# Kernel optimization log

Measured on AMD Instinct MI355X. Metric: run time of the kernel, lower is better.

Reference implementation:

```python
import math
import jax, jax.numpy as jnp
from jax import lax

D_MODEL = 2048
BATCH = 4
SEQ = 4096
DEPTH = 4

GRID_W = 64
CTX_LEN = 256
HEAD_DIM = 128
W_GDN = D_MODEL // 4
W_GQA = D_MODEL // 2
W_LRU = D_MODEL - W_GDN - W_GQA
GDN_HEADS = W_GDN // HEAD_DIM
GDN_CHUNK = 64
GDN_CONV = 4
GQA_Q_HEADS = W_GQA // HEAD_DIM
GQA_KV_HEADS = GQA_Q_HEADS // 4
Q_BLOCK = 128
ROPE_THETA = 10000.0
LRU_BLOCKS = 8
LRU_BLOCK = W_LRU // LRU_BLOCKS
LRU_CONV = 4
LRU_C = 8.0
FFN_DIM = ((8 * D_MODEL // 3 + 127) // 128) * 128
FFN_CONV = 3
N_MOD = 6
EPS = 1e-6
IN_SPLITS = (3 * W_GDN, W_GDN, GDN_HEADS, GDN_HEADS, GDN_HEADS, GDN_HEADS,
             W_GQA, GQA_KV_HEADS * HEAD_DIM, GQA_KV_HEADS * HEAD_DIM, W_LRU, W_LRU)
IN_COLS = 4 * W_GDN + 4 * GDN_HEADS + W_GQA + 2 * GQA_KV_HEADS * HEAD_DIM + 2 * W_LRU


def rmsnorm(x, g):
    xf = x.astype(jnp.float32)
    y = xf * lax.rsqrt(jnp.mean(xf * xf, axis=-1, keepdims=True) + EPS)
    return y.astype(x.dtype) * g


def l2norm(x):
    xf = x.astype(jnp.float32)
    return (xf * lax.rsqrt(jnp.sum(xf * xf, axis=-1, keepdims=True) + EPS)).astype(x.dtype)


def modulate(h, shift, scale):
    return h * (1 + scale) + shift


def adaln(cond, w, b):
    return jax.nn.silu(cond) @ w + b


def depthwise_conv(x, w, pad_left):
    width, t = w.shape[0], x.shape[1]
    xp = jnp.pad(x, ((0, 0), (pad_left, width - 1 - pad_left), (0, 0)))
    y = xp[:, 0:t] * w[0]
    for j in range(1, width):
        y = y + xp[:, j:j + t] * w[j]
    return y


def identity(t):
    return t


def reverse(t):
    return jnp.flip(t, axis=1)


def split_columns(p):
    bounds, acc = [], 0
    for s in IN_SPLITS[:-1]:
        acc += s
        bounds.append(acc)
    return jnp.split(p, bounds, axis=-1)


def axial_rope_tables(n_tokens):
    rows = n_tokens // GRID_W
    row = jnp.repeat(jnp.arange(rows, dtype=jnp.float32), GRID_W)
    col = jnp.tile(jnp.arange(GRID_W, dtype=jnp.float32), rows)
    axis_dim = HEAD_DIM // 2
    inv_freq = ROPE_THETA ** (-jnp.arange(0, axis_dim, 2, dtype=jnp.float32) / axis_dim)
    ang = jnp.concatenate([row[:, None] * inv_freq, col[:, None] * inv_freq], axis=-1)
    return jnp.cos(ang), jnp.sin(ang)


def apply_axial_rope(x, cos, sin):
    b, t, h, d = x.shape
    xr = x.reshape(b, t, h, 2, 2, d // 4)
    x1, x2 = xr[..., 0, :], xr[..., 1, :]
    c = cos.reshape(t, 1, 2, d // 4)
    s = sin.reshape(t, 1, 2, d // 4)
    out = jnp.stack([x1 * c - x2 * s, x2 * c + x1 * s], axis=-2)
    return out.reshape(b, t, h, d).astype(x.dtype)


def gated_delta_chunked(q, k, v, log_a, beta, s0):
    b, t, h, dk = q.shape
    dv = v.shape[-1]
    n = t // GDN_CHUNK

    def chunks(z):
        z = z.astype(jnp.float32).reshape(b, n, GDN_CHUNK, h, *z.shape[3:])
        return jnp.moveaxis(z, (1, 3), (0, 2))

    qc, kc, vc = chunks(q), chunks(k), chunks(v)
    la, bt = chunks(log_a), chunks(beta)
    g = jnp.cumsum(la, axis=-1)
    idx = jnp.arange(GDN_CHUNK)
    incl = idx[:, None] >= idx[None, :]
    strict = idx[:, None] > idx[None, :]
    dmask = jnp.exp(jnp.where(incl, g[..., :, None] - g[..., None, :], -jnp.inf))
    kb = kc * bt[..., None]
    lower = jnp.einsum('nbhcd,nbhsd->nbhcs', kb, kc) * jnp.where(strict, dmask, 0.0)
    lhs = lower + jnp.eye(GDN_CHUNK, dtype=jnp.float32)
    rhs = jnp.concatenate([vc * bt[..., None], kb * jnp.exp(g)[..., None]], axis=-1)
    sol = lax.linalg.triangular_solve(lhs, rhs, left_side=True, lower=True, unit_diagonal=True)
    u, w = sol[..., :dv], sol[..., dv:]
    attn = jnp.einsum('nbhcd,nbhsd->nbhcs', qc, kc) * dmask
    q_dec = qc * jnp.exp(g)[..., None]
    g_last = g[..., -1]
    k_dec = kc * jnp.exp(g_last[..., None] - g)[..., None]

    def step(s, xs):
        u_i, w_i, q_i, a_i, k_i, gl_i = xs
        v_new = u_i - jnp.einsum('bhcd,bhde->bhce', w_i, s)
        o_i = jnp.einsum('bhcd,bhde->bhce', q_i, s) + jnp.einsum('bhcs,bhse->bhce', a_i, v_new)
        s = s * jnp.exp(gl_i)[..., None, None] + jnp.einsum('bhcd,bhce->bhde', k_i, v_new)
        return s, o_i

    s_final, o = lax.scan(step, s0.astype(jnp.float32), (u, w, q_dec, attn, k_dec, g_last))
    o = jnp.moveaxis(o, (0, 2), (1, 3)).reshape(b, t, h, dv)
    return o.astype(v.dtype), s_final


def gdn_stream(parts, conv_w, a_log, dt_bias):
    qkv, z, b_f, b_b, a_f, a_b = parts
    b, t, _ = qkv.shape
    qkv = jax.nn.silu(depthwise_conv(qkv, conv_w, GDN_CONV // 2))
    q, k, v = jnp.split(qkv, 3, axis=-1)
    q = l2norm(q.reshape(b, t, GDN_HEADS, HEAD_DIM)) * (HEAD_DIM ** -0.5)
    k = l2norm(k.reshape(b, t, GDN_HEADS, HEAD_DIM))
    v = v.reshape(b, t, GDN_HEADS, HEAD_DIM)
    a_log = a_log.astype(jnp.float32)
    dt_bias = dt_bias.astype(jnp.float32)
    dirs = []
    for d, (a_raw, b_raw) in enumerate(((a_f, b_f), (a_b, b_b))):
        log_a = -jnp.exp(a_log[d]) * jax.nn.softplus(a_raw.astype(jnp.float32) + dt_bias[d])
        dirs.append((log_a, jax.nn.sigmoid(b_raw.astype(jnp.float32))))
    return q, k, v, z, dirs


def gated_rmsnorm(o, z, g):
    b, t, h, dv = o.shape
    y = rmsnorm(o, g) * jax.nn.silu(z.reshape(b, t, h, dv))
    return y.reshape(b, t, h * dv)


def gdn_mixer(parts_l, parts_c, conv_w, a_log, dt_bias, norm_g, ctx_out):
    ql, kl, vl, zl, dl = gdn_stream(parts_l, conv_w, a_log, dt_bias)
    qc, kc, vc, zc, dc = gdn_stream(parts_c, conv_w, a_log, dt_bias)
    s0 = jnp.zeros((qc.shape[0], GDN_HEADS, HEAD_DIM, HEAD_DIM), jnp.float32)
    outs_l, outs_c = [], []
    for d, f in enumerate((identity, reverse)):
        (la_c, bt_c), (la_l, bt_l) = dc[d], dl[d]
        oc, sc = gated_delta_chunked(f(qc), f(kc), f(vc), f(la_c), f(bt_c), s0)
        ol, _ = gated_delta_chunked(f(ql), f(kl), f(vl), f(la_l), f(bt_l), sc)
        outs_l.append(f(ol))
        outs_c.append(f(oc))
    y_l = gated_rmsnorm(outs_l[0] + outs_l[1], zl, norm_g)
    y_c = gated_rmsnorm(outs_c[0] + outs_c[1], zc, norm_g) if ctx_out else None
    return y_l, y_c


def block_attention(q, k, v):
    b, t, hq, d = q.shape
    hkv = k.shape[2]
    grp = hq // hkv
    nb = t // Q_BLOCK
    qb = q.reshape(b, nb, Q_BLOCK, hkv, grp, d).swapaxes(0, 1)
    scale = d ** -0.5

    def one_block(qi):
        s = jnp.einsum('bqkgd,bskd->bkgqs', qi, k).astype(jnp.float32) * scale
        p = jax.nn.softmax(s, axis=-1).astype(v.dtype)
        return jnp.einsum('bkgqs,bskd->bqkgd', p, v)

    o = lax.map(one_block, qb)
    return o.swapaxes(0, 1).reshape(b, t, hq * d)


def gqa_mixer(parts_l, parts_c, q_norm_g, k_norm_g, cos, sin, ctx_out):
    def heads(q, k, v):
        b, t, _ = q.shape
        return (rmsnorm(q.reshape(b, t, GQA_Q_HEADS, HEAD_DIM), q_norm_g),
                rmsnorm(k.reshape(b, t, GQA_KV_HEADS, HEAD_DIM), k_norm_g),
                v.reshape(b, t, GQA_KV_HEADS, HEAD_DIM))

    ql, kl, vl = heads(*parts_l)
    qc, kc, vc = heads(*parts_c)
    ql = apply_axial_rope(ql, cos, sin)
    kl = apply_axial_rope(kl, cos, sin)
    y_l = block_attention(ql, jnp.concatenate([kl, kc], axis=1), jnp.concatenate([vl, vc], axis=1))
    y_c = block_attention(qc, kc, vc) if ctx_out else None
    return y_l, y_c


def linear_combine(left, right):
    a1, b1 = left
    a2, b2 = right
    return a1 * a2, a2 * b1 + b2


def rglru(x, gate_w, gate_b, lam, h0):
    b, t, _ = x.shape
    xb = x.reshape(b, t, LRU_BLOCKS, LRU_BLOCK)
    gates = jnp.einsum('btnd,gnde->gbtne', xb, gate_w).reshape(2, b, t, W_LRU) + gate_b[:, None, None, :]
    gates = jax.nn.sigmoid(gates.astype(jnp.float32))
    r, i = gates[0], gates[1]
    log_a = -LRU_C * r * jax.nn.softplus(-lam.astype(jnp.float32))
    a = jnp.exp(log_a)
    u = jnp.sqrt(-jnp.expm1(2.0 * log_a)) * (i * x.astype(jnp.float32))
    u = u.at[:, 0].add(a[:, 0] * h0)
    _, h = lax.associative_scan(linear_combine, (a, u), axis=1)
    return h.astype(x.dtype), h[:, -1]


def lru_mixer(parts_l, parts_c, conv_w, conv_b, gate_w, gate_b, lam, ctx_out):
    xl, gl = parts_l
    xc, gc = parts_c
    xl = depthwise_conv(xl, conv_w, LRU_CONV // 2) + conv_b
    xc = depthwise_conv(xc, conv_w, LRU_CONV // 2) + conv_b
    h0 = jnp.zeros((xc.shape[0], W_LRU), jnp.float32)
    outs_l, outs_c = [], []
    for d, f in enumerate((identity, reverse)):
        hc, hc_last = rglru(f(xc), gate_w[d], gate_b[d], lam[d], h0)
        hl, _ = rglru(f(xl), gate_w[d], gate_b[d], lam[d], hc_last)
        outs_l.append(f(hl))
        outs_c.append(f(hc))
    y_l = jax.nn.gelu(gl) * (outs_l[0] + outs_l[1])
    y_c = jax.nn.gelu(gc) * (outs_c[0] + outs_c[1]) if ctx_out else None
    return y_l, y_c


def conv_ffn(h, w_up, conv_w, conv_b, w_down):
    u = depthwise_conv(h @ w_up, conv_w, FFN_CONV // 2) + conv_b
    gate, up = jnp.split(u, 2, axis=-1)
    return (jax.nn.silu(gate) * up) @ w_down


def trunk_layer(x, ctx, mod_l, mod_c, cos, sin, norm1_g, norm2_g, w_in,
                gdn_conv_w, gdn_a_log, gdn_dt_bias, gdn_norm_g, q_norm_g, k_norm_g,
                lru_conv_w, lru_conv_b, lru_gate_w, lru_gate_b, lru_lambda,
                w_out, ffn_w_up, ffn_conv_w, ffn_conv_b, ffn_w_down, ctx_out):
    sh1_l, sc1_l, g1_l, sh2_l, sc2_l, g2_l = jnp.split(mod_l, N_MOD, axis=-1)
    sh1_c, sc1_c, g1_c, sh2_c, sc2_c, g2_c = jnp.split(mod_c, N_MOD, axis=-1)
    h_l = modulate(rmsnorm(x, norm1_g), sh1_l, sc1_l)
    h_c = modulate(rmsnorm(ctx, norm1_g), sh1_c, sc1_c)
# ... rest of the reference not shown
```

## Files before the change

### kernel.hip

```cpp
#include <hip/hip_runtime.h>
#include <hip/hip_bf16.h>
#include <cstdio>
#include <cstdint>
#ifndef MK_ONE_LAUNCH
#define MK_ONE_LAUNCH 1
#endif
#ifndef DUP_PH
#define DUP_PH -1
#endif
#ifndef DUP_SUB
#define DUP_SUB 0
#endif
#ifndef DUP_BAR
#define DUP_BAR 0
#endif
namespace pg8 {
#define PG8_LAS __attribute__((address_space(3)))
typedef unsigned short bf16_t;
typedef short bf16x8 __attribute__((ext_vector_type(8)));
typedef float f32x4 __attribute__((ext_vector_type(4)));
typedef unsigned u32x4 __attribute__((ext_vector_type(4)));
constexpr int BM = 256, BK = 64, HALF = 128, HTB = HALF * BK * 2  , STAGE_BYTES = 8 * HTB, NXCD = 8, WGM = 8;

__host__ __device__ __forceinline__ int lds_byte(int r, int c) { const int st = (r >> 4) * 2 + (c >> 5), rr = r & 15, cc = c & 31, ob = rr * 64 + cc * 2; return st * 1024 + (ob ^ (((ob >> 9) & 1) << 5)); }
__host__ __device__ __forceinline__ void stage_rc(int b, int& R, int& C) { const int st = b / 1024, sb = b % 1024, swz = sb ^ (((sb >> 9) & 1) << 5); R = (st >> 1) * 16 + swz / 64; C = (st & 1) * 32 + (swz % 64) / 2; }
__host__ __device__ __forceinline__ int perm32(int rho) { const int n = rho >> 4, i = rho & 15; return 8 * (i >> 2) + 4 * n + (i & 3); }

struct Unit { int pm, pn, koff, nt, split; };
struct Gemm { const bf16_t* A; const bf16_t* Bt; int M, N, K; };

struct StaticOrder {
    int nM, nN, nwg, G, c, ntk;
    __host__ __device__ void init(int M, int N, int G_, int c_, int K_) { nM = M / BM; nN = N / BM; nwg = nM * nN; G = G_; c = c_; ntk = K_ / BK; }
    __host__ __device__ bool next(int i, Unit& u) const {
        const long L = (long)i * G + c; if (L >= nwg) return false;
        int wgid = (int)L; { const int q = nwg / NXCD, r = nwg % NXCD, xcd = wgid % NXCD, off = wgid / NXCD; wgid = (xcd < r ? xcd * (q + 1) : r * (q + 1) + (xcd - r) * q) + off; }
        const int nig = WGM * nN, gid = wgid / nig, fm = gid * WGM, gsz = (nM - fm) < WGM ? (nM - fm) : WGM;
        u.pm = fm + ((wgid % nig) % gsz); u.pn = (wgid % nig) / gsz; u.koff = 0; u.nt = ntk; u.split = 0; return true;
    }
    __device__ __forceinline__ void a_ready(const Unit&) const {}
    __device__ __forceinline__ void done(const Unit&) const {}
};
struct TailSplitOrder {
    StaticOrder full, all; int G, c, nbk, tail;
    __host__ __device__ void init(int M, int N, int G_, int c_, int K_) { G = G_; c = c_; nbk = K_ / 128; tail = (G_ == 256 && M == 68 * BM && N == 8 * BM) ? 1 : 0; full.init(64 * BM, N, G_, c_, K_); all.init(M, N, G_, c_, K_); }
    __host__ __device__ bool next(int i, Unit& u) const {
        if (!tail) return all.next(i, u);
        if (i < 2) return full.next(i, u);
        if (i > 2) return false;
        const int t = c >> 3, p = c & 7, base = nbk >> 3, rem = nbk & 7, start = p * base + (p < rem ? p : rem), len = base + (p < rem ? 1 : 0);
        u.pm = 64 + (t >> 3); u.pn = t & 7; u.koff = start * 128; u.nt = 2 * len; u.split = p + 1; return true;
    }
    __device__ __forceinline__ void a_ready(const Unit&) const {}
    __device__ __forceinline__ void done(const Unit&) const {}
};


__device__ __forceinline__ unsigned cvt_pk_bf16(float lo, float hi) { unsigned r; asm volatile("v_cvt_pk_bf16_f32 %0, %1, %2" : "=v"(r) : "v"(lo), "v"(hi)); return r; }
typedef float f32x2 __attribute__((ext_vector_type(2)));

struct EpiStoreF32 {
    static constexpr bool PERM = false, AFTER_DRAIN = false;
    float* C; int ldc;
    __device__ __forceinline__ void operator()(const f32x4 (&acc)[2][2][4][2], const Unit& u, int wr, int wc, int fr, int fq) const {
        const int row0 = u.pm * BM + wr * 64 + fr, col0 = u.pn * BM + wc * 32 + 4 * fq;
#pragma unroll
        for (int ai = 0; ai < 2; ++ai)
#pragma unroll
            for (int m = 0; m < 4; ++m) { float* rowp = C + (size_t)(row0 + ai * HALF + m * 16) * ldc + col0;
#pragma unroll
                for (int bj = 0; bj < 2; ++bj)
#pragma unroll
                    for (int n = 0; n < 2; ++n) *(f32x4*)(rowp + bj * HALF + n * 16) = acc[ai][bj][m][n]; }
    }
};
struct EpiResGate {
    static constexpr bool PERM = true, AFTER_DRAIN = false;
    bf16_t* X; int ldc; const float* gate; int gstride; bf16_t* slab;
    __device__ __forceinline__ void operator()(const f32x4 (&acc)[2][2][4][2], const Unit& u, int wr, int wc, int fr, int fq) const {
        const int row0 = u.pm * BM + wr * 64 + fr, col0 = u.pn * BM + wc * 32 + 8 * fq;
        const int bidx = u.pm < 64 ? (u.pm >> 4) : 4;
        const float* gp = gate + (size_t)bidx * gstride + col0;
        f32x4 gv[2][2];
#pragma unroll
        for (int bj = 0; bj < 2; ++bj)
#pragma unroll
            for (int n = 0; n < 2; ++n) gv[bj][n] = *(const f32x4*)(gp + bj * HALF + 4 * n);
        if (u.split) {
            bf16_t* base = slab + ((size_t)(u.split - 1) * 1024 - 16384) * ldc;
#pragma unroll
            for (int ai = 0; ai < 2; ++ai)
#pragma unroll
                for (int m = 0; m < 4; ++m) { bf16_t* rowp = base + (size_t)(row0 + ai * HALF + m * 16) * ldc + col0;
#pragma unroll
                    for (int bj = 0; bj < 2; ++bj) { const f32x4 v0 = gv[bj][0] * acc[ai][bj][m][0], v1 = gv[bj][1] * acc[ai][bj][m][1];
                        u32x4 w; w.x = cvt_pk_bf16(v0[0], v0[1]); w.y = cvt_pk_bf16(v0[2], v0[3]); w.z = cvt_pk_bf16(v1[0], v1[1]); w.w = cvt_pk_bf16(v1[2], v1[3]);
                        *(u32x4*)(rowp + bj * HALF) = w; } }
        } else {
#pragma unroll
            for (int ai = 0; ai < 2; ++ai) { u32x4 x[4][2];
#pragma unroll
                for (int m = 0; m < 4; ++m) { const bf16_t* rowp = X + (size_t)(row0 + ai * HALF + m * 16) * ldc + col0;
#pragma unroll
                    for (int bj = 0; bj < 2; ++bj) x[m][bj] = *(const u32x4*)(rowp + bj * HALF); }
#pragma unroll
                for (int m = 0; m < 4; ++m) { bf16_t* rowp = X + (size_t)(row0 + ai * HALF + m * 16) * ldc + col0;
#pragma unroll
                    for (int bj = 0; bj < 2; ++bj) { const u32x4 xw = x[m][bj];
                        const f32x4 x0 = {__builtin_bit_cast(float, xw.x << 16), __builtin_bit_cast(float, xw.x & 0xffff0000u), __builtin_bit_cast(float, xw.y << 16), __builtin_bit_cast(float, xw.y & 0xffff0000u)};
                        const f32x4 x1 = {__builtin_bit_cast(float, xw.z << 16), __builtin_bit_cast(float, xw.z & 0xffff0000u), __builtin_bit_cast(float, xw.w << 16), __builtin_bit_cast(float, xw.w & 0xffff0000u)};
                        const f32x4 v0 = x0 + gv[bj][0] * acc[ai][bj][m][0], v1 = x1 + gv[bj][1] * acc[ai][bj][m][1];
                        u32x4 w; w.x = cvt_pk_bf16(v0[0], v0[1]); w.y = cvt_pk_bf16(v0[2], v0[3]); w.z = cvt_pk_bf16(v1[0], v1[1]); w.w = cvt_pk_bf16(v1[2], v1[3]);
                        *(u32x4*)(rowp + bj * HALF) = w; } }
                asm volatile("" ::: "memory"); }
        }
    }
};
struct EpiStoreBf16 {
    static constexpr bool PERM = true, AFTER_DRAIN = false;
    bf16_t* O; int ldc;
    __device__ __forceinline__ void operator()(const f32x4 (&acc)[2][2][4][2], const Unit& u, int wr, int wc, int fr, int fq) const {
        const int row0 = u.pm * BM + wr * 64 + fr, col0 = u.pn * BM + wc * 32 + 8 * fq;
#pragma unroll
        for (int ai = 0; ai < 2; ++ai)
#pragma unroll
            for (int m = 0; m < 4; ++m) { bf16_t* rowp = O + (size_t)(row0 + ai * HALF + m * 16) * ldc + col0;
#pragma unroll
                for (int bj = 0; bj < 2; ++bj) { const f32x4 v0 = acc[ai][bj][m][0], v1 = acc[ai][bj][m][1];
                    u32x4 w; w.x = cvt_pk_bf16(v0[0], v0[1]); w.y = cvt_pk_bf16(v0[2], v0[3]); w.z = cvt_pk_bf16(v1[0], v1[1]); w.w = cvt_pk_bf16(v1[2], v1[3]);
                    *(u32x4*)(rowp + bj * HALF) = w; } }
    }
// ... 651 lines not shown
#pragma unroll
        for (int e = 0; e < 8; ++e) bias[e] = cs == 3 ? lconv_b[8 * lane + e] : 0.f;
        const v4u z4 = {0u, 0u, 0u, 0u};
#define LDROW(row) (((row) >= 0 && (row) < MT) ? __builtin_nontemporal_load((const v4u*)(pc + (size_t)(row) * NINP)) : z4)
        v4u w0 = LDROW(m0 - 2), w1 = LDROW(m0 - 1), w2 = LDROW(m0), cur[8], nxt[8];
#pragma unroll
        for (int i = 0; i < 8; ++i) cur[i] = LDROW(m0 + 1 + i);
#pragma unroll 1
        for (int r0 = 0; r0 < SEG; r0 += 8) {
#pragma unroll
            for (int i = 0; i < 8; ++i) nxt[i] = (r0 + 8 + i < SEG) ? LDROW(m0 + r0 + 9 + i) : z4;
#pragma unroll
            for (int i = 0; i < 8; ++i) { if (r0 + i < SEG) { const int m = m0 + r0 + i; const RowInfo ri = row_info(m);
                const v4u w3 = cur[i];
                float acc[8], f[8];
#pragma unroll
                for (int e = 0; e < 8; ++e) acc[e] = bias[e];
                if (ri.t >= 2) { unpack8(w0, f);
#pragma unroll
                    for (int e = 0; e < 8; ++e) acc[e] += w[0][e] * f[e]; }
                if (ri.t >= 1) { unpack8(w1, f);
#pragma unroll
                    for (int e = 0; e < 8; ++e) acc[e] += w[1][e] * f[e]; }
                unpack8(w2, f);
#pragma unroll
                for (int e = 0; e < 8; ++e) acc[e] += w[2][e] * f[e];
                if (ri.t + 1 < ri.T) { unpack8(w3, f);
#pragma unroll
                    for (int e = 0; e < 8; ++e) acc[e] += w[3][e] * f[e]; }
                if (cs < 3) {
#pragma unroll
                    for (int e = 0; e < 8; ++e) acc[e] = siluf_(acc[e]);
                    if (cs < 2) { float ss = 0.f;
#pragma unroll
                        for (int e = 0; e < 8; ++e) ss += acc[e] * acc[e];
                        ss += __shfl_xor(ss, 1); ss += __shfl_xor(ss, 2); ss += __shfl_xor(ss, 4); ss += __shfl_xor(ss, 8);
                        float rn = __builtin_amdgcn_rsqf(ss + EPS); if (cs == 0) rn *= 0.08838834764831845f;
#pragma unroll
                        for (int e = 0; e < 8; ++e) acc[e] *= rn; }
                    v4u o; o.x = pk2(acc[0], acc[1]); o.y = pk2(acc[2], acc[3]); o.z = pk2(acc[4], acc[5]); o.w = pk2(acc[6], acc[7]);
                    *(v4u*)(QKVC + (size_t)m * 1536 + cs * 512 + 8 * lane) = o;
                } else { float* dst = XC + (size_t)m * 512 + 8 * lane;
                    *(f32x4*)dst = (f32x4){acc[0], acc[1], acc[2], acc[3]}; *(f32x4*)(dst + 4) = (f32x4){acc[4], acc[5], acc[6], acc[7]}; }
                w0 = w1; w1 = w2; w2 = w3; } }
#pragma unroll
            for (int i = 0; i < 8; ++i) cur[i] = nxt[i];
        }
#undef LDROW
    }
    { const int a = (lane >> 2) & 1, j4 = lane & 3;
      const int offq = (lane >> 3) * 128 + a * 64 + 8 * j4, offk = ((lane >> 3) & 1) * 128 + a * 64 + 8 * j4;
      f32x4 gl[2][4];
#pragma unroll
      for (int part = 0; part < 2; ++part) { const float* gn = (part == 0 ? qg : kg) + a * 64 + 8 * j4; gl[part][0] = *(const f32x4*)gn; gl[part][1] = *(const f32x4*)(gn + 4); gl[part][2] = *(const f32x4*)(gn + 32); gl[part][3] = *(const f32x4*)(gn + 36); }
      const float nea = -expf(a_log[lane & 7]), dtb = dt_bias[lane & 7];
      TokLd A, B; int m = gw;
      if (m < MT) tok_issue(A, m, P, PS, ROPE, offq, offk, a, j4, lane);
      for (; m < MT; m += 2 * ngw) { const int m2 = m + ngw, m3 = m2 + ngw;
          if (m2 < MT) tok_issue(B, m2, P, PS, ROPE, offq, offk, a, j4, lane);
          tok_finish(A, m, gl, nea, dtb, LAB, QB, KB, VB, offq, offk, lane);
          if (m3 < MT) tok_issue(A, m3, P, PS, ROPE, offq, offk, a, j4, lane);
          if (m2 < MT) tok_finish(B, m2, gl, nea, dtb, LAB, QB, KB, VB, offq, offk, lane);
      } }
}
DI void ph_small_cols(const bf16* H, const bf16* WIN, float* PS, int gw, int ngw, int lane) {
    const int r16 = lane & 15, q = lane >> 4;
    for (int tile = gw; tile < MT / 16; tile += ngw) {
        const bf16* ap = H + ((size_t)tile * 16 + r16) * DM + 8 * q; const bf16* bp = WIN + ((size_t)4608 + r16) * DM + 8 * q;
        f32x4 acc = {0.f, 0.f, 0.f, 0.f};
        for (int k0 = 0; k0 < DM / 32; k0 += 16) { bf16x8 a[16], b[16];
#pragma unroll
            for (int i = 0; i < 16; ++i) { a[i] = *(const bf16x8*)(ap + (k0 + i) * 32); b[i] = *(const bf16x8*)(bp + (k0 + i) * 32); }
#pragma unroll
            for (int i = 0; i < 16; ++i) acc = __builtin_amdgcn_mfma_f32_16x16x32_bf16(a[i], b[i], acc, 0, 0, 0); }
#pragma unroll
        for (int r = 0; r < 4; ++r) PS[((size_t)tile * 16 + 4 * q + r) * 16 + r16] = acc[r];
    }
}

struct GdnRegs { v4u qq[2], kq[2], vq[2]; float la, be; };
DI void gdn_issue(GdnRegs& R, int t2, const bf16* QKVC, const float* LAB, int tid) {
    const int h = t2 & 3, rb = (t2 >> 2) * 64; asm volatile("" : "+v"(tid));
#pragma unroll
    for (int e = 0; e < 2; ++e) { const int p = tid + 512 * e, a = p >> 4, c8 = (p & 15) * 8; const bf16* src = QKVC + (size_t)(rb + a) * 1536 + h * 128 + c8;
        R.qq[e] = __builtin_nontemporal_load((const v4u*)src); R.kq[e] = __builtin_nontemporal_load((const v4u*)(src + 512)); R.vq[e] = __builtin_nontemporal_load((const v4u*)(src + 1024)); }
    R.la = 0.f; R.be = 0.f;
    if (tid < 128) { const int d = tid >> 6, a = tid & 63; R.la = LAB[(size_t)(rb + a) * 16 + d * 4 + h]; R.be = LAB[(size_t)(rb + a) * 16 + 8 + d * 4 + h]; }
}
DI void gdn_chunk_task(int t2, int t2next, GdnRegs& R, const bf16* QKVC, const float* LAB, unsigned char* GT, float* GG, LAS unsigned char* lds, int tid) {
    const int h = t2 & 3, sc = t2 >> 2;
    const int wave = __builtin_amdgcn_readfirstlane(tid >> 6), lane = tid & 63, c32 = lane & 31, hf = lane >> 5;
    LAS unsigned char* Kb = lds;
    LAS unsigned char* Qb = lds + 17408;
    LAS unsigned char* KTb = lds + 34816;
    LAS unsigned char* VTb = lds + 53248;
    LAS float* Lt = (LAS float*)(lds + 71680);
    LAS unsigned char* TVW = lds + 104448;
    LAS float* laS = (LAS float*)(lds + 141312);
    LAS float* beS = laS + 128;
    LAS float* GS = beS + 128;
    unsigned char* gt0 = GT + (size_t)(t2 * 2) * GT_BYTES; unsigned char* gt1 = gt0 + GT_BYTES;
    gdn_issue(R, t2, QKVC, LAB, tid); (void)t2next;
    if (tid < 128) { laS[tid] = R.la; beS[tid] = R.be; }
    BAR_LDS();
    if (tid < 128) { const int d = tid >> 6, a = tid & 63; float g = 0.f;
        if (d == 0) { for (int j = 0; j <= a; ++j) g += laS[j]; } else { for (int j = a; j < 64; ++j) g += laS[64 + j]; }
        GS[tid] = g; }
    BAR_LDS();
    if (tid < 2) GG[t2 * 2 + tid] = expf(tid == 0 ? GS[63] : GS[64]);
#pragma unroll
    for (int e = 0; e < 2; ++e) { const int p = tid + 512 * e, a = p >> 4, c8 = (p & 15) * 8; const v4u kw = R.kq[e], qw = R.qq[e], vw = R.vq[e];
        *(LAS v4u*)(Kb + a * 272 + c8 * 2) = kw; *(LAS v4u*)(Qb + a * 272 + c8 * 2) = qw;
#pragma unroll
        for (int q = 0; q < 8; ++q) { *(LAS bf16*)(KTb + (c8 + q) * 144 + a * 2) = (bf16)(kw[q >> 1] >> (16 * (q & 1))); *(LAS bf16*)(VTb + (c8 + q) * 144 + a * 2) = (bf16)(vw[q >> 1] >> (16 * (q & 1))); }
        float qf[8]; unpack8(qw, qf);
#pragma unroll
        for (int d = 0; d < 2; ++d) { const float s_ = fexp_(GS[d * 64 + a]); const int ip = d ? 63 - a : a; unsigned char* qd = (d ? gt1 : gt0) + GT_QD + (size_t)ip * 256;
            v2u o0, o1; o0.x = pk2(qf[0] * s_, qf[1] * s_); o0.y = pk2(qf[2] * s_, qf[3] * s_); o1.x = pk2(qf[4] * s_, qf[5] * s_); o1.y = pk2(qf[6] * s_, qf[7] * s_);
            *(v2u*)(qd + gperm(c8) * 2) = o0; *(v2u*)(qd + gperm(c8 + 4) * 2) = o1; } }
    BAR_LDS();
    if (wave < 7) {
        const bool isqk = wave >= 3; const int ta = isqk ? ((wave - 3) >> 1) : (wave > 0 ? 1 : 0), tb = isqk ? ((wave - 3) & 1) : (wave > 1 ? 1 : 0);
        f32x16 acc;
#pragma unroll
        for (int r = 0; r < 16; ++r) acc[r] = 0.f;
        const LAS unsigned char* ap = (isqk ? Qb : Kb) + (32 * ta + c32) * 272 + hf * 16; const LAS unsigned char* bp = Kb + (32 * tb + c32) * 272 + hf * 16;
#pragma unroll
        for (int s = 0; s < 8; ++s) acc = __builtin_amdgcn_mfma_f32_32x32x16_bf16(*(const LAS bf16x8*)(ap + 32 * s), *(const LAS bf16x8*)(bp + 32 * s), acc, 0, 0, 0);
        const int bt = 32 * tb + c32; const float G0b = GS[bt], G1b = GS[64 + bt], be1b = beS[64 + bt];
#pragma unroll
        for (int r = 0; r < 16; ++r) { const int at = 32 * ta + crow32(r, hf); const float G0a = GS[at], G1a = GS[64 + at], c = acc[r];
            if (!isqk) { if (at > bt) { Lt[bt * 64 + at] = beS[at] * c * fexp_(G0a - G0b); Lt[4096 + (63 - at) * 64 + (63 - bt)] = be1b * c * fexp_(G1b - G1a); } }
            else { if (ta >= tb) ((bf16*)(gt0 + GT_AT))[at * 64 + gperm(bt)] = (bf16)f2bf(at >= bt ? c * fexp_(G0a - G0b) : 0.f);
                   if (ta <= tb) ((bf16*)(gt1 + GT_AT))[(63 - at) * 64 + gperm(63 - bt)] = (bf16)f2bf(at <= bt ? c * fexp_(G1a - G1b) : 0.f); } }
    }
    BAR_LDS();
    if (wave < 2) {
        const int d = wave, c = lane; float x[64];
        const LAS float* Lb = Lt + d * 4096; asm volatile("" : "+v"(Lb));
#pragma unroll
        for (int i = 0; i < 64; ++i) x[i] = (i == c) ? 1.f : 0.f;
#pragma unroll
        for (int j = 0; j < 63; ++j) { const float xj = x[j];
#pragma unroll
            for (int i4 = (j + 1) / 4; i4 < 16; ++i4) { const f32x4 l4 = *(const LAS f32x4*)(Lb + j * 64 + 4 * i4);
                if (4 * i4 + 0 > j) x[4 * i4 + 0] -= l4.x * xj; if (4 * i4 + 1 > j) x[4 * i4 + 1] -= l4.y * xj;
                if (4 * i4 + 2 > j) x[4 * i4 + 2] -= l4.z * xj; if (4 * i4 + 3 > j) x[4 * i4 + 3] -= l4.w * xj; }
            if ((j & 3) == 3) asm volatile("" ::: "memory"); }
        const int ac = d ? 63 - c : c; const float bc = beS[d * 64 + ac], bec = bc * fexp_(GS[d * 64 + ac]);
        LAS unsigned char* tv = TVW + (d * 2) * 9216 + ac * 2; asm volatile("" : "+v"(tv));
#pragma unroll
        for (int i = 0; i < 64; ++i) { *(LAS bf16*)(tv + i * 144) = (bf16)f2bf(x[i] * bc); *(LAS bf16*)(tv + 9216 + i * 144) = (bf16)f2bf(x[i] * bec); }
    } else {
        for (int it = tid - 128; it < 2048; it += 384) { const int d = it >> 10, dd = (it >> 3) & 127, g8 = it & 7, grp = g8 >> 1, hp = g8 & 1; const float glast = d ? GS[64] : GS[63];
            unsigned w[4];
#pragma unroll
            for (int t = 0; t < 8; t += 2) { const int i0 = 16 * grp + 8 * (t >> 2) + 4 * hp + (t & 3), a0 = d ? 63 - i0 : i0, a1 = d ? a0 - 1 : a0 + 1;
                const float k0 = __builtin_bit_cast(float, (unsigned)(*(const LAS bf16*)(KTb + dd * 144 + a0 * 2)) << 16), k1 = __builtin_bit_cast(float, (unsigned)(*(const LAS bf16*)(KTb + dd * 144 + a1 * 2)) << 16);
                w[t >> 1] = pk2(k0 * fexp_(glast - GS[d * 64 + a0]), k1 * fexp_(glast - GS[d * 64 + a1])); }
            v4u o; o.x = w[0]; o.y = w[1]; o.z = w[2]; o.w = w[3];
            *(v4u*)((d ? gt1 : gt0) + GT_KT + (size_t)(dd * 64 + 16 * grp + 8 * hp) * 2) = o; }
    }
    BAR_LDS();
    { const int mi = wave >> 1, d = mi >> 1, isw = mi & 1, it = wave & 1;
      const LAS unsigned char* ap = TVW + (d * 2 + isw) * 9216 + (32 * it + c32) * 144 + hf * 16; const LAS unsigned char* bp = (isw ? KTb : VTb) + c32 * 144 + hf * 16;
      bf16x8 af[4];
#pragma unroll
      for (int s = 0; s < 4; ++s) af[s] = *(const LAS bf16x8*)(ap + 32 * s);
      unsigned char* go = d ? gt1 : gt0;
#pragma unroll
      for (int ct = 0; ct < 4; ++ct) { f32x16 acc;
#pragma unroll
          for (int r = 0; r < 16; ++r) acc[r] = 0.f;
          if (isw) {
#pragma unroll
              for (int s = 0; s < 4; ++s) acc = __builtin_amdgcn_mfma_f32_32x32x16_bf16(af[s], *(const LAS bf16x8*)(bp + ct * 32 * 144 + 32 * s), acc, 0, 0, 0);
              bf16* wp = (bf16*)(go + GT_NW) + gperm(32 * ct + c32);
#pragma unroll
              for (int r = 0; r < 16; ++r) wp[(32 * it + crow32(r, hf)) * 128] = (bf16)f2bf(-acc[r]);
          } else {
#pragma unroll
              for (int s = 0; s < 4; ++s) acc = __builtin_amdgcn_mfma_f32_32x32x16_bf16(*(const LAS bf16x8*)(bp + ct * 32 * 144 + 32 * s), af[s], acc, 0, 0, 0);
              bf16* up = (bf16*)(go + GT_UT) + gperm(32 * it + c32);
#pragma unroll
              for (int r = 0; r < 16; ++r) up[(32 * ct + crow32(r, hf)) * 64] = (bf16)f2bf(acc[r]); } } }
    BAR_LDS();
}
DI void lru_chunk_item(int item, const float* XC, const bf16* GWT, const float* gate_b, const float* lam, bf16* LA, bf16* LU, float* LCT, LAS unsigned char* lds, int tid) {
    const int rt = item >> 3, n = item & 7, rb = rt * 64;
    const int wave = __builtin_amdgcn_readfirstlane(tid >> 6), lane = tid & 63, c32 = lane & 31, hf = lane >> 5;
    LAS float* xs = (LAS float*)lds;
    LAS unsigned char* xb = lds + 64 * 65 * 4;
    LAS float* as_ = (LAS float*)(lds + 64 * 65 * 4 + 64 * 144);
    LAS float* us = as_ + 2 * 64 * 64;
#pragma unroll
    for (int e = 0; e < 2; ++e) { const int idx = tid + 512 * e, r = idx >> 4, c4 = (idx & 15) * 4; const f32x4 v = __builtin_nontemporal_load((const f32x4*)(XC + (size_t)(rb + r) * 512 + n * 64 + c4));
        xs[r * 65 + c4] = v.x; xs[r * 65 + c4 + 1] = v.y; xs[r * 65 + c4 + 2] = v.z; xs[r * 65 + c4 + 3] = v.w;
        v2u w; w.x = pk2(v.x, v.y); w.y = pk2(v.z, v.w); *(LAS v2u*)(xb + r * 144 + c4 * 2) = w; }
    BAR_LDS();
    { const int dir = wave >> 2, half = (wave >> 1) & 1, rtile = wave & 1, e = 32 * half + c32, ch = n * 64 + e;
      f32x16 acc0, acc1;
#pragma unroll
      for (int r = 0; r < 16; ++r) { acc0[r] = 0.f; acc1[r] = 0.f; }
      const bf16* b0p = GWT + ((size_t)((dir * 2 + 0) * 8 + n) * 64 + e) * 64 + 8 * hf; const bf16* b1p = GWT + ((size_t)((dir * 2 + 1) * 8 + n) * 64 + e) * 64 + 8 * hf;
      bf16x8 bw0[4], bw1[4];
#pragma unroll
      for (int s = 0; s < 4; ++s) { bw0[s] = *(const bf16x8*)(b0p + 16 * s); bw1[s] = *(const bf16x8*)(b1p + 16 * s); }
#pragma unroll
      for (int s = 0; s < 4; ++s) { const bf16x8 a = *(const LAS bf16x8*)(xb + (32 * rtile + c32) * 144 + (16 * s + 8 * hf) * 2);
          acc0 = __builtin_amdgcn_mfma_f32_32x32x16_bf16(a, bw0[s], acc0, 0, 0, 0);
          acc1 = __builtin_amdgcn_mfma_f32_32x32x16_bf16(a, bw1[s], acc1, 0, 0, 0); }
      const float gb0 = gate_b[(dir * 2 + 0) * 512 + ch], gb1 = gate_b[(dir * 2 + 1) * 512 + ch], spl = softplusf_(-lam[dir * 512 + ch]);
#pragma unroll
      for (int r = 0; r < 16; ++r) { const int row = 32 * rtile + crow32(r, hf); const float xv = xs[row * 65 + e];
          const float rgt = sigmoidf_(acc0[r] + gb0), igt = sigmoidf_(acc1[r] + gb1); const float a = fexp_(-8.0f * rgt * spl);
          as_[(dir * 64 + row) * 64 + e] = a; us[(dir * 64 + row) * 64 + e] = sqrtf(fmaxf(1.0f - a * a, 0.f)) * (igt * xv); } }
    BAR_LDS();
    if (wave < 2) { const int dir = wave, e = lane, ch = n * 64 + e; float hl = 0.f, cp = 1.f;
        const LAS float* ap = as_ + dir * 4096 + e; const LAS float* up = us + dir * 4096 + e; const size_t ob = ((size_t)dir * MT + rb) * 512 + ch;
#pragma unroll 16
        for (int i = 0; i < 64; ++i) { const int r = dir ? 63 - i : i; const float a = ap[r * 64], u = up[r * 64]; hl = a * hl + u; cp *= a; __builtin_nontemporal_store((bf16)f2bf(hl), LU + ob + (size_t)r * 512); __builtin_nontemporal_store((bf16)f2bf(cp), LA + ob + (size_t)r * 512); }
        float* ct = LCT + (((size_t)dir * NCHUNK + rt) * 512 + ch) * 2; ct[0] = cp; ct[1] = hl; }
    BAR_LDS();
}
template <bool ALLOW_FIXED>
DI void ph_attention(const bf16* QB, const bf16* KB, const bf16* VB, bf16* Y, int u0, int nunits, char* lds, int ustride, const float* qg, const float* kg) {
    bool fixed = false;
    if constexpr (ALLOW_FIXED) { int t_ = threadIdx.x; asm volatile("" : "+v"(t_)); const int lane = t_ & 63;
        float mq = fmaxf(fabsf(qg[lane]), fabsf(qg[64 + lane])), mk = fmaxf(fabsf(kg[lane]), fabsf(kg[64 + lane]));
#pragma unroll
        for (int o = 1; o < 64; o <<= 1) { mq = fmaxf(mq, __shfl_xor(mq, o)); mk = fmaxf(mk, __shfl_xor(mk, o)); }
        const float B = 11.313708499f * 1.02f * mq * mk;
        fixed = __builtin_amdgcn_readfirstlane((int)(B <= 40.f)) != 0; }
    for (int u = u0; u < nunits; u += ustride) {
        size_t qrow, kvrow; int hq, kvh, seq;
// ... 186 lines not shown
        for (int half = 0; half < 2; ++half) { const int o = half * FF;
            f32x4 a0 = *(const f32x4*)(cb + o + j), a1 = *(const f32x4*)(cb + o + j + 4);
#pragma unroll
            for (int tap = 0; tap < 3; ++tap) { const float* src = tap == 0 ? rp : (tap == 1 ? rc : rn); const bool ok = tap == 0 ? hp : (tap == 1 ? true : hn);
                if (ok) { a0 += *(const f32x4*)(cw + tap * FF2 + o + j) * *(const f32x4*)(src + o); a1 += *(const f32x4*)(cw + tap * FF2 + o + j + 4) * *(const f32x4*)(src + o + 4); } }
            r[half][0] = a0.x; r[half][1] = a0.y; r[half][2] = a0.z; r[half][3] = a0.w; r[half][4] = a1.x; r[half][5] = a1.y; r[half][6] = a1.z; r[half][7] = a1.w; }
        v4u w; w.x = pk2(siluf_(r[0][0]) * r[1][0], siluf_(r[0][1]) * r[1][1]); w.y = pk2(siluf_(r[0][2]) * r[1][2], siluf_(r[0][3]) * r[1][3]);
        w.z = pk2(siluf_(r[0][4]) * r[1][4], siluf_(r[0][5]) * r[1][5]); w.w = pk2(siluf_(r[0][6]) * r[1][6], siluf_(r[0][7]) * r[1][7]);
        *(v4u*)(A + (size_t)row * FF + j) = w;
    }
}
DI void ph_final_norm(const bf16* X, const float* g, float* out, int gw, int ngw, int lane) {
    for (int m = gw; m < ML; m += ngw) {
        const v4u* xr = (const v4u*)(X + (size_t)m * DM) + lane; v4u xb[4]; f32x4 v[8]; float ss = 0.f;
#pragma unroll
        for (int j = 0; j < 4; ++j) xb[j] = xr[64 * j];
#pragma unroll
        for (int j = 0; j < 4; ++j) { v[2 * j] = (f32x4){bf_lo(xb[j].x), bf_hi(xb[j].x), bf_lo(xb[j].y), bf_hi(xb[j].y)}; v[2 * j + 1] = (f32x4){bf_lo(xb[j].z), bf_hi(xb[j].z), bf_lo(xb[j].w), bf_hi(xb[j].w)}; }
#pragma unroll
        for (int j = 0; j < 8; ++j) ss += (v[j].x * v[j].x + v[j].y * v[j].y) + (v[j].z * v[j].z + v[j].w * v[j].w);
        const float rstd = 1.0f / sqrtf(wave_sum(ss) * (1.0f / DM) + EPS);
        f32x4* orow = (f32x4*)(out + (size_t)m * DM) + 2 * lane;
        f32x4 gg[8];
#pragma unroll
        for (int j = 0; j < 8; ++j) gg[j] = *(const f32x4*)(g + 512 * (j >> 1) + 8 * lane + 4 * (j & 1));
#pragma unroll
        for (int j = 0; j < 8; ++j) orow[128 * (j >> 1) + (j & 1)] = v[j] * rstd * gg[j];
    }
}

#ifndef MK_ONE_LAUNCH
#define MK_ONE_LAUNCH 1
#endif
#ifndef TESTSEL
#define TESTSEL 0
#endif
#ifndef PH_MASK
#define PH_MASK 0xFFFFFFFFu
#endif
#define PHEN(j) (((PH_MASK) >> (j)) & 1u)
#ifndef DUP_PH
#define DUP_PH -1
#endif
#ifndef DUP_SUB
#define DUP_SUB 0
#endif
#define REP(j) for (int rep_ = 0; rep_ < ((DUP_PH) == (j) ? 2 : 1); ++rep_)
constexpr int NPH = 2 + 12 * DEPTH + 1;
struct Args { const float* in[26]; float* out; unsigned char* ws; int ph_lo, ph_hi; };
typedef __attribute__((address_space(4))) Args KArgs;
__global__ void __launch_bounds__(512, 2) fwd_kernel(Args args) {
    extern __shared__ __attribute__((aligned(16))) unsigned char lds_raw[];
    LAS unsigned char* lds = (LAS unsigned char*)lds_raw;
    volatile LAS unsigned* MISC = (volatile LAS unsigned*)(lds + MISC_OFF);
    const int G0 = gridDim.x, bid = blockIdx.x;
    const int lo = args.ph_lo, hi = args.ph_hi;
    for (int u = threadIdx.x; u < 64; u += 512) MISC[u] = 0u;
    __syncthreads();
    XcdBarrier bar;
    { unsigned* bw = (unsigned*)(args.ws + WS_CTL) + CW_BAR; bar.bar = bw; bar.x = 0; bar.st = nullptr; if (hi - lo > 1) bar = xcd_barrier_post(bw, MISC + 8); }
#define IN(k) (lo <= (k) && (k) < hi)
#ifndef DUP_BAR
#define DUP_BAR 0
#endif
#define SEAM(k) do { if (IN(k) && IN((k) + 1)) { xcd_barrier(bar); if (DUP_BAR) xcd_barrier(bar); } } while (0)
#define WSL() int tid = threadIdx.x; asm volatile("" : "+v"(tid)); int G = G0; asm volatile("" : "+s"(G)); const int ngw = G * 8; (void)ngw; const int lane = tid & 63, wave = __builtin_amdgcn_readfirstlane(tid >> 6), gw = bid * 8 + wave; (void)lane; (void)gw; GAS unsigned char* ws = (GAS unsigned char*)args.ws; asm volatile("" : "+s"(ws)); const KArgs* ka = (const KArgs*)__builtin_amdgcn_kernarg_segment_ptr(); asm volatile("" : "+s"(ka))
#define INP(k) ((const float*)((const GAS float*)ka->in[k]))
#define W_(type, off) ((type*)((GAS type*)(ws + (off))))

    if (PHEN(0) && IN(0)) { WSL(); ph_prologue_a(INP(0), INP(2), INP(1), INP(3), INP(4), W_(bf16, WS_X), W_(float, WS_ROPE), W_(float, WS_MODP), lds, bid, G, tid);
        __syncthreads(); ph_wconv(INP(8), INP(20), INP(21), INP(24), INP(17), W_(bf16, WS_WIN), W_(bf16, WS_WOUT), W_(bf16, WS_WUP), W_(bf16, WS_WDN), W_(bf16, WS_GWT), lds, gw, ngw, wave, lane); SEAM(0); }
    if (PHEN(1) && IN(1)) { WSL(); ph_prologue_b(INP(5), W_(float, WS_MODP), W_(float, WS_MOD), bid, G, tid); SEAM(1); }
    for (int L = 0; L < DEPTH; ++L) {
        const int pb = 2 + 12 * L;
        if (pb + 12 <= lo || pb >= hi) continue;
        const bool ctx_out = L < DEPTH - 1; const int Mrows = ctx_out ? MT : ML;
        const size_t wset = (L & 1) ? (WS_WSET1 - WS_WIN) : 0;
        if (PHEN(2) && IN(pb + 0)) { REP(2) { WSL();
            ph_norm_mod(W_(bf16, WS_X), INP(6) + L * DM, W_(float, WS_MOD) + (size_t)L * 5 * NMODV, 0, DM, W_(bf16, WS_H), MT, (L > 0 && G == 256) ? W_(bf16, WS_SLAB) : nullptr, gw, ngw, lane);
            }
            SEAM(pb + 0); }
        if (PHEN(3) && IN(pb + 1)) { REP(3) { WSL();
            pg8::Gemm g{W_(bf16, WS_H), W_(bf16, WS_WIN + wset), MT, 4608, DM}; pg8::StaticOrder S; S.init(MT, 4608, G, bid, DM); pg8::EpiStoreBf16 E{W_(bf16, WS_P), NINP};
            pg8::gemm_phase<pg8::EpiStoreBf16, pg8::StaticOrder, true, true>(lds, g, S, E);
            ph_small_cols(W_(bf16, WS_H), W_(bf16, WS_WIN + wset), W_(float, WS_PS), gw, ngw, lane);
            }
            SEAM(pb + 1); }
        if (PHEN(4) && IN(pb + 2)) { REP(4) { WSL();
            ph_tokprep(W_(bf16, WS_P), W_(float, WS_PS), INP(9) + (size_t)L * 4 * 1536, INP(10) + L * 8, INP(11) + L * 8, INP(13) + L * 128, INP(14) + L * 128, W_(float, WS_ROPE),
                       INP(15) + (size_t)L * 4 * 512, INP(16) + L * 512, W_(bf16, WS_QKVC), W_(float, WS_LAB), W_(bf16, WS_QB), W_(bf16, WS_KB), W_(bf16, WS_VB), W_(float, WS_XC), gw, ngw, lane);
            }
            SEAM(pb + 2); }
        if (PHEN(5) && IN(pb + 3)) { REP(5) { WSL();
            if (TESTSEL != 2 && !(rep_ == 1 && DUP_SUB == 2)) { GdnRegs GR;
                for (int it = bid; it < NGTASK / 2; it += G) { int t2 = tid; asm volatile("" : "+v"(t2));
                    gdn_chunk_task(it, it + G < NGTASK / 2 ? it + G : -1, GR, W_(bf16, WS_QKVC), W_(float, WS_LAB), W_(unsigned char, WS_GT), W_(float, WS_GG), lds, t2); } }
            const bool bal = (G == 256); const int li0 = bal ? (bid >= 64 ? bid - 64 : NGTASK) : bid, lis = bal ? 192 : G, lie = bal ? 576 : NGTASK;
            if (TESTSEL != 1 && !(rep_ == 1 && DUP_SUB == 1)) for (int it = li0; it < lie; it += lis) { int t2 = tid; asm volatile("" : "+v"(t2));
                lru_chunk_item(it, W_(float, WS_XC), W_(bf16, WS_GWT + wset), INP(18) + L * 2 * 2 * 512, INP(19) + L * 2 * 512, W_(bf16, WS_LA), W_(bf16, WS_LU), W_(float, WS_LCT), lds, t2); }
            }
            SEAM(pb + 3); }
        if (PHEN(7) && IN(pb + 4)) { REP(7) { WSL();
            if (bid < 32) { if (!(rep_ == 1 && DUP_SUB == 2)) { __syncthreads(); gdn_scan_chain(bid, W_(unsigned char, WS_GT), W_(float, WS_GG), W_(bf16, WS_OF), W_(bf16, WS_OB), lds, tid); } }
            else if (bid >= 40 && !(rep_ == 1 && DUP_SUB == 1)) {
                if (G == 256) for (int it = 576 + bid - 40; it < NGTASK; it += 216) { int t2 = tid; asm volatile("" : "+v"(t2));
                    lru_chunk_item(it, W_(float, WS_XC), W_(bf16, WS_GWT + wset), INP(18) + L * 2 * 2 * 512, INP(19) + L * 2 * 512, W_(bf16, WS_LA), W_(bf16, WS_LU), W_(float, WS_LCT), lds, t2); }
                if (G == 256 && ctx_out && rep_ == 0) { __syncthreads();
                    ph_attention<false>(W_(bf16, WS_QB), W_(bf16, WS_KB), W_(bf16, WS_VB), W_(bf16, WS_Y), 512 + (bid - 40), 544, (char*)lds_raw, 216, nullptr, nullptr); }
                if (L + 1 < DEPTH) { const size_t wn = ((L + 1) & 1) ? (WS_WSET1 - WS_WIN) : 0;
                    __syncthreads();
                    ph_wconv(INP(8) + (size_t)(L + 1) * DM * 4624, INP(20) + (size_t)(L + 1) * DM * DM, INP(21) + (size_t)(L + 1) * DM * FF2, INP(24) + (size_t)(L + 1) * FF * DM, INP(17) + (size_t)(L + 1) * 2 * 2 * 8 * 4096,
                             W_(bf16, WS_WIN + wn), W_(bf16, WS_WOUT + wn), W_(bf16, WS_WUP + wn), W_(bf16, WS_WDN + wn), W_(bf16, WS_GWT + wn), lds, (bid - 40) * 8 + wave, (G - 40) * 8, wave, lane); } }
            }
            SEAM(pb + 4); }
        if (PHEN(6) && IN(pb + 5)) { REP(6) { WSL();
            if (bid >= G - 8 && rep_ == 0) ph_lru_carry(W_(float, WS_LCT), W_(float, WS_LCI), bid - (G - 8), tid);
            ph_attention<true>(W_(bf16, WS_QB), W_(bf16, WS_KB), W_(bf16, WS_VB), W_(bf16, WS_Y), bid, (ctx_out && G != 256) ? 544 : 512, (char*)lds_raw, G, INP(13) + L * 128, INP(14) + L * 128);
            }
            SEAM(pb + 5); }
        if (PHEN(8) && IN(pb + 6)) { REP(8) { WSL();
            ph_post(W_(bf16, WS_P), W_(bf16, WS_OF), W_(bf16, WS_OB), INP(12) + L * 128, W_(bf16, WS_LA), W_(bf16, WS_LU), W_(float, WS_LCI), W_(bf16, WS_Y), Mrows, gw, ngw, lane);
            }
            SEAM(pb + 6); }
        if (PHEN(9) && IN(pb + 7)) { REP(9) { WSL();
            pg8::Gemm g{W_(bf16, WS_Y), W_(bf16, WS_WOUT + wset), Mrows, DM, DM}; pg8::TailSplitOrder S; S.init(Mrows, DM, G, bid, DM); pg8::EpiResGate E{rep_ ? W_(bf16, WS_BIG + 160 * MiB + 2 * MiB) : W_(bf16, WS_X), DM, W_(float, WS_MOD) + (size_t)L * 5 * NMODV + 2 * DM, NMODV, W_(bf16, WS_SLAB)};
            pg8::gemm_phase<pg8::EpiResGate, pg8::TailSplitOrder, false, true>(lds, g, S, E);
            }
            SEAM(pb + 7); }
        if (PHEN(10) && IN(pb + 8)) { REP(10) { WSL();
            ph_norm_mod(W_(bf16, WS_X), INP(7) + L * DM, W_(float, WS_MOD) + (size_t)L * 5 * NMODV, 3 * DM, 4 * DM, W_(bf16, WS_H), Mrows, (ctx_out && G == 256) ? W_(bf16, WS_SLAB) : nullptr, gw, ngw, lane);
            }
            SEAM(pb + 8); }
        if (PHEN(11) && IN(pb + 9)) { REP(11) { WSL();
            pg8::Gemm g{W_(bf16, WS_H), W_(bf16, WS_WUP + wset), Mrows, FF2, DM}; pg8::StaticOrder S; S.init(Mrows, FF2, G, bid, DM);
            pg8::EpiConvGlu E{W_(bf16, WS_A), FF, INP(22) + (size_t)L * 3 * FF2, INP(23) + (size_t)L * FF2, W_(float, WS_U), lds + 131072};
            pg8::gemm_phase<pg8::EpiConvGlu, pg8::StaticOrder, true, true>(lds, g, S, E);
            }
            SEAM(pb + 9); }
        if (PHEN(12) && IN(pb + 10)) { REP(12) { WSL();
            ph_convfix(W_(float, WS_U), INP(22) + (size_t)L * 3 * FF2, INP(23) + (size_t)L * FF2, W_(bf16, WS_A), Mrows / 256, bid, G, tid);
            }
            SEAM(pb + 10); }
        if (PHEN(13) && IN(pb + 11)) { REP(13) { WSL();
            pg8::Gemm g{W_(bf16, WS_A), W_(bf16, WS_WDN + wset), Mrows, DM, FF}; pg8::TailSplitOrder S; S.init(Mrows, DM, G, bid, FF); pg8::EpiResGate E{rep_ ? W_(bf16, WS_BIG + 560 * MiB) : W_(bf16, WS_X), DM, W_(float, WS_MOD) + (size_t)L * 5 * NMODV + 5 * DM, NMODV, W_(bf16, WS_SLAB)};
            pg8::gemm_phase<pg8::EpiResGate, pg8::TailSplitOrder, false, true>(lds, g, S, E);
            }
            SEAM(pb + 11); }
    }
    if (PHEN(14) && IN(NPH - 1)) { WSL(); ph_final_norm(W_(bf16, WS_X), INP(25), (float*)((GAS float*)ka->out), gw, ngw, lane); }
#undef IN
#undef SEAM
#undef WSL
#undef INP
#undef W_
}

extern "C" void kernel_launch(void* const* d_in, const int* in_sizes, int n_in, void* d_out, int out_size, void* d_ws, size_t ws_size, hipStream_t stream) {
    static int grid = 0;
    if (grid == 0) {
        if (n_in != 26 || out_size != ML * DM || ws_size < WS_END) { fprintf(stderr, "kernel_launch: unexpected shapes (n_in %d out %d ws %zu, need ws >= %zu)\n", n_in, out_size, ws_size, (size_t)WS_END); grid = -1; return; }
        int dev = 0, cus = 0, per_cu = 0;
        if (hipGetDevice(&dev) != hipSuccess || hipDeviceGetAttribute(&cus, hipDeviceAttributeMultiprocessorCount, dev) != hipSuccess) { grid = -1; return; }
        if (hipFuncSetAttribute((const void*)fwd_kernel, hipFuncAttributeMaxDynamicSharedMemorySize, LDS_BYTES) != hipSuccess) { fprintf(stderr, "kernel_launch: hipFuncSetAttribute failed\n"); grid = -1; return; }
        if (hipOccupancyMaxActiveBlocksPerMultiprocessor(&per_cu, (const void*)fwd_kernel, 512, LDS_BYTES) != hipSuccess || per_cu < 1) { fprintf(stderr, "kernel_launch: occupancy query says %d blocks per CU\n", per_cu); }
        (void)hipGetLastError();
        grid = cus;
    }
    if (grid < 0) return;
    (void)hipMemsetAsync((char*)d_ws + WS_CTL, 0, CTL_ZERO_BYTES, stream);
    Args a{};
    for (int i = 0; i < 26; ++i) a.in[i] = (const float*)d_in[i];
    a.out = (float*)d_out; a.ws = (unsigned char*)d_ws;
#if MK_ONE_LAUNCH
    a.ph_lo = 0; a.ph_hi = NPH;
    hipLaunchKernelGGL(fwd_kernel, dim3(grid), dim3(512), LDS_BYTES, stream, a);
#else
    for (int p = 0; p < NPH; ++p) { a.ph_lo = p; a.ph_hi = p + 1; hipLaunchKernelGGL(fwd_kernel, dim3(grid), dim3(512), LDS_BYTES, stream, a); }
#endif
    const hipError_t le = hipPeekAtLastError();
    if (le != hipSuccess) fprintf(stderr, "kernel_launch: launch failed: %s\n", hipGetErrorName(le));
}
```

Measured before the change: 9.207 ms.

## Retune GDN chunk prefix sums, triangular solve pipelining, and GEMM tile orders

Several unrelated changes land together. The GDN chunk task now computes its decay prefix and suffix sums with wave shuffles instead of serial LDS loops, dropping one barrier. The triangular inverse is rewritten to use packed f32x2 arithmetic and double-buffered column loads separated by scheduling barriers. The Q/K/V load-to-lane mapping is permuted, probably to reduce LDS bank conflicts. The tail-split GEMM order gets a custom tile mapping for its full tiles, and one template boolean is flipped on the input, output and down-projection GEMMs, which changes pipeline behaviour with some risk to register pressure.

```diff
diff --git a/kernel.hip b/kernel.hip
--- a/kernel.hip
+++ b/kernel.hip
@@ -46,7 +46,8 @@
     __host__ __device__ void init(int M, int N, int G_, int c_, int K_) { G = G_; c = c_; nbk = K_ / 128; tail = (G_ == 256 && M == 68 * BM && N == 8 * BM) ? 1 : 0; full.init(64 * BM, N, G_, c_, K_); all.init(M, N, G_, c_, K_); }
     __host__ __device__ bool next(int i, Unit& u) const {
         if (!tail) return all.next(i, u);
-        if (i < 2) return full.next(i, u);
+        if (i < 2) {
+            const int x = c & 7, j = c >> 3; u.pm = 8 * x + 4 * i + (j & 3); u.pn = j >> 2; u.koff = 0; u.nt = full.ntk; u.split = 0; return true; }
         if (i > 2) return false;
         const int t = c >> 3, p = c & 7, base = nbk >> 3, rem = nbk & 7, start = p * base + (p < rem ? p : rem), len = base + (p < rem ? 1 : 0);
         u.pm = 64 + (t >> 3); u.pn = t & 7; u.koff = start * 128; u.nt = 2 * len; u.split = p + 1; return true;
@@ -864,7 +865,7 @@
 DI void gdn_issue(GdnRegs& R, int t2, const bf16* QKVC, const float* LAB, int tid) {
     const int h = t2 & 3, rb = (t2 >> 2) * 64; asm volatile("" : "+v"(tid));
 #pragma unroll
-    for (int e = 0; e < 2; ++e) { const int p = tid + 512 * e, a = p >> 4, c8 = (p & 15) * 8; const bf16* src = QKVC + (size_t)(rb + a) * 1536 + h * 128 + c8;
+    for (int e = 0; e < 2; ++e) { const int p = tid + 512 * e, a = ((p >> 2) & 15) + 16 * ((p >> 6) & 3), c8 = ((p & 3) + 4 * (p >> 8)) * 8; const bf16* src = QKVC + (size_t)(rb + a) * 1536 + h * 128 + c8;
         R.qq[e] = __builtin_nontemporal_load((const v4u*)src); R.kq[e] = __builtin_nontemporal_load((const v4u*)(src + 512)); R.vq[e] = __builtin_nontemporal_load((const v4u*)(src + 1024)); }
     R.la = 0.f; R.be = 0.f;
     if (tid < 128) { const int d = tid >> 6, a = tid & 63; R.la = LAB[(size_t)(rb + a) * 16 + d * 4 + h]; R.be = LAB[(size_t)(rb + a) * 16 + 8 + d * 4 + h]; }
@@ -883,15 +884,15 @@
     LAS float* GS = beS + 128;
     unsigned char* gt0 = GT + (size_t)(t2 * 2) * GT_BYTES; unsigned char* gt1 = gt0 + GT_BYTES;
     gdn_issue(R, t2, QKVC, LAB, tid); (void)t2next;
-    if (tid < 128) { laS[tid] = R.la; beS[tid] = R.be; }
-    BAR_LDS();
-    if (tid < 128) { const int d = tid >> 6, a = tid & 63; float g = 0.f;
-        if (d == 0) { for (int j = 0; j <= a; ++j) g += laS[j]; } else { for (int j = a; j < 64; ++j) g += laS[64 + j]; }
+    if (tid < 128) { beS[tid] = R.be;
+        const int d = tid >> 6, a = tid & 63; float g = R.la;
+#pragma unroll
+        for (int o = 1; o < 64; o <<= 1) { const float t = d == 0 ? __shfl_up(g, o) : __shfl_down(g, o); if (d == 0 ? (a >= o) : (a + o < 64)) g += t; }
         GS[tid] = g; }
     BAR_LDS();
     if (tid < 2) GG[t2 * 2 + tid] = expf(tid == 0 ? GS[63] : GS[64]);
 #pragma unroll
-    for (int e = 0; e < 2; ++e) { const int p = tid + 512 * e, a = p >> 4, c8 = (p & 15) * 8; const v4u kw = R.kq[e], qw = R.qq[e], vw = R.vq[e];
+    for (int e = 0; e < 2; ++e) { const int p = tid + 512 * e, a = ((p >> 2) & 15) + 16 * ((p >> 6) & 3), c8 = ((p & 3) + 4 * (p >> 8)) * 8; const v4u kw = R.kq[e], qw = R.qq[e], vw = R.vq[e];
         *(LAS v4u*)(Kb + a * 272 + c8 * 2) = kw; *(LAS v4u*)(Qb + a * 272 + c8 * 2) = qw;
 #pragma unroll
         for (int q = 0; q < 8; ++q) { *(LAS bf16*)(KTb + (c8 + q) * 144 + a * 2) = (bf16)(kw[q >> 1] >> (16 * (q & 1))); *(LAS bf16*)(VTb + (c8 + q) * 144 + a * 2) = (bf16)(vw[q >> 1] >> (16 * (q & 1))); }
@@ -918,21 +919,33 @@
     }
     BAR_LDS();
     if (wave < 2) {
-        const int d = wave, c = lane; float x[64];
+        const int d = wave, c = lane; f32x2 xp[32];
         const LAS float* Lb = Lt + d * 4096; asm volatile("" : "+v"(Lb));
 #pragma unroll
-        for (int i = 0; i < 64; ++i) x[i] = (i == c) ? 1.f : 0.f;
-#pragma unroll
-        for (int j = 0; j < 63; ++j) { const float xj = x[j];
-#pragma unroll
-            for (int i4 = (j + 1) / 4; i4 < 16; ++i4) { const f32x4 l4 = *(const LAS f32x4*)(Lb + j * 64 + 4 * i4);
-                if (4 * i4 + 0 > j) x[4 * i4 + 0] -= l4.x * xj; if (4 * i4 + 1 > j) x[4 * i4 + 1] -= l4.y * xj;
-                if (4 * i4 + 2 > j) x[4 * i4 + 2] -= l4.z * xj; if (4 * i4 + 3 > j) x[4 * i4 + 3] -= l4.w * xj; }
-            if ((j & 3) == 3) asm volatile("" ::: "memory"); }
+        for (int i = 0; i < 32; ++i) xp[i] = (f32x2){(2 * i == c) ? 1.f : 0.f, (2 * i + 1 == c) ? 1.f : 0.f};
+        f32x4 LA[16], LB[16];
+#define T_LOADCOL(buf, j) do { _Pragma("unroll") for (int i4 = ((j) + 1) / 4; i4 < 16; ++i4) buf[i4] = *(const LAS f32x4*)(Lb + (j) * 64 + 4 * i4); } while (0)
+#define T_COMPCOL(buf, j) do { const float xj = xp[(j) >> 1][(j) & 1]; const f32x2 xj2 = {xj, xj}; _Pragma("unroll") for (int i4 = ((j) + 1) / 4; i4 < 16; ++i4) { const f32x4 l4 = buf[i4]; \
+            if (4 * i4 > (j)) xp[2 * i4] -= (f32x2){l4.x, l4.y} * xj2; else if (4 * i4 + 1 > (j)) xp[2 * i4][1] -= l4.y * xj; \
+            if (4 * i4 + 2 > (j)) xp[2 * i4 + 1] -= (f32x2){l4.z, l4.w} * xj2; else if (4 * i4 + 3 > (j)) xp[2 * i4 + 1][1] -= l4.w * xj; } } while (0)
+        T_LOADCOL(LA, 0);
+#pragma unroll
+        for (int j = 0; j < 63; j += 2) {
+            __builtin_amdgcn_sched_barrier(0);
+            if (j + 1 < 63) T_LOADCOL(LB, j + 1);
+            __builtin_amdgcn_sched_barrier(0);
+            T_COMPCOL(LA, j);
+            __builtin_amdgcn_sched_barrier(0);
+            if (j + 2 < 63) T_LOADCOL(LA, j + 2);
+            __builtin_amdgcn_sched_barrier(0);
+            if (j + 1 < 63) T_COMPCOL(LB, j + 1);
+        }
+#undef T_LOADCOL
+#undef T_COMPCOL
         const int ac = d ? 63 - c : c; const float bc = beS[d * 64 + ac], bec = bc * fexp_(GS[d * 64 + ac]);
         LAS unsigned char* tv = TVW + (d * 2) * 9216 + ac * 2; asm volatile("" : "+v"(tv));
 #pragma unroll
-        for (int i = 0; i < 64; ++i) { *(LAS bf16*)(tv + i * 144) = (bf16)f2bf(x[i] * bc); *(LAS bf16*)(tv + 9216 + i * 144) = (bf16)f2bf(x[i] * bec); }
+        for (int i = 0; i < 64; ++i) { const float xi = xp[i >> 1][i & 1]; *(LAS bf16*)(tv + i * 144) = (bf16)f2bf(xi * bc); *(LAS bf16*)(tv + 9216 + i * 144) = (bf16)f2bf(xi * bec); }
     } else {
         for (int it = tid - 128; it < 2048; it += 384) { const int d = it >> 10, dd = (it >> 3) & 127, g8 = it & 7, grp = g8 >> 1, hp = g8 & 1; const float glast = d ? GS[64] : GS[63];
             unsigned w[4];
@@ -1285,7 +1298,7 @@
             SEAM(pb + 0); }
         if (PHEN(3) && IN(pb + 1)) { REP(3) { WSL();
             pg8::Gemm g{W_(bf16, WS_H), W_(bf16, WS_WIN + wset), MT, 4608, DM}; pg8::StaticOrder S; S.init(MT, 4608, G, bid, DM); pg8::EpiStoreBf16 E{W_(bf16, WS_P), NINP};
-            pg8::gemm_phase<pg8::EpiStoreBf16, pg8::StaticOrder, true, true>(lds, g, S, E);
+            pg8::gemm_phase<pg8::EpiStoreBf16, pg8::StaticOrder, false, true>(lds, g, S, E);
             ph_small_cols(W_(bf16, WS_H), W_(bf16, WS_WIN + wset), W_(float, WS_PS), gw, ngw, lane);
             }
             SEAM(pb + 1); }
@@ -1327,7 +1340,7 @@
             SEAM(pb + 6); }
         if (PHEN(9) && IN(pb + 7)) { REP(9) { WSL();
             pg8::Gemm g{W_(bf16, WS_Y), W_(bf16, WS_WOUT + wset), Mrows, DM, DM}; pg8::TailSplitOrder S; S.init(Mrows, DM, G, bid, DM); pg8::EpiResGate E{rep_ ? W_(bf16, WS_BIG + 160 * MiB + 2 * MiB) : W_(bf16, WS_X), DM, W_(float, WS_MOD) + (size_t)L * 5 * NMODV + 2 * DM, NMODV, W_(bf16, WS_SLAB)};
-            pg8::gemm_phase<pg8::EpiResGate, pg8::TailSplitOrder, false, true>(lds, g, S, E);
+            pg8::gemm_phase<pg8::EpiResGate, pg8::TailSplitOrder, true, true>(lds, g, S, E);
             }
             SEAM(pb + 7); }
         if (PHEN(10) && IN(pb + 8)) { REP(10) { WSL();
@@ -1346,7 +1359,7 @@
             SEAM(pb + 10); }
         if (PHEN(13) && IN(pb + 11)) { REP(13) { WSL();
             pg8::Gemm g{W_(bf16, WS_A), W_(bf16, WS_WDN + wset), Mrows, DM, FF}; pg8::TailSplitOrder S; S.init(Mrows, DM, G, bid, FF); pg8::EpiResGate E{rep_ ? W_(bf16, WS_BIG + 560 * MiB) : W_(bf16, WS_X), DM, W_(float, WS_MOD) + (size_t)L * 5 * NMODV + 5 * DM, NMODV, W_(bf16, WS_SLAB)};
-            pg8::gemm_phase<pg8::EpiResGate, pg8::TailSplitOrder, false, true>(lds, g, S, E);
+            pg8::gemm_phase<pg8::EpiResGate, pg8::TailSplitOrder, true, true>(lds, g, S, E);
             }
             SEAM(pb + 11); }
     }
```

After: 9.066 ms, median of 2. About the same (-1.5%).
